# Kernel tuning notes

Measured on AMD Instinct MI355X. Metric: run time of the kernel, lower is better.

The kernel has to match this reference:

```python
"""Hybrid bidirectional encoder trunk: DEPTH pre-norm residual layers, each with one
parallel-head-group token mixer (differential attention | LongNet-style dilated
sliding-window attention | multi-head latent attention) followed by a gated MLP with
a centred depthwise convolution, then a final RMSNorm.

Inputs : x (BATCH, SEQ, D_MODEL) float32 plus per-layer parameters stacked on a
         leading DEPTH axis.
Output : (BATCH, SEQ, D_MODEL).
"""
import math
import jax, jax.numpy as jnp
from jax import lax
import numpy as np

D_MODEL = 1024
BATCH = 16
SEQ = 2048
DEPTH = 4

D_MIX = D_MODEL
A_HEADS = 4
A_QK_DIM = 32
A_V_DIM = 64
B_HEADS = 4
B_DIM = 64
B_CONFIGS = ((128, 1), (512, 4), (2048, 16))
B_BLOCK = 64
C_HEADS = 8
C_NOPE = 64
C_ROPE = 32
C_V = 64
C_Q_RANK = 256
C_KV_RANK = 128
ROPE_BASE = 10000.0
D_FF = 2816
CONV_W = 3
Q_BLOCK = 128
EPS = 1e-6
NEG = -1e30

A_Q_COLS = A_HEADS * 2 * A_QK_DIM
A_K_COLS = A_HEADS * 2 * A_QK_DIM
A_V_COLS = A_HEADS * A_V_DIM
B_COLS = B_HEADS * B_DIM
IN_SPLITS = (A_Q_COLS, A_K_COLS, A_V_COLS, B_COLS, B_COLS, B_COLS,
             C_Q_RANK, C_KV_RANK, C_ROPE)
N_IN = sum(IN_SPLITS)


def _alibi_slopes():
    n = A_HEADS + B_HEADS
    s = (2.0 ** (-8.0 * np.arange(1, n + 1) / n)).astype(np.float32)
    return jnp.asarray(s[0::2]), jnp.asarray(s[1::2])


def _rmsnorm(x, g):
    xf = x.astype(jnp.float32)
    y = xf * lax.rsqrt(jnp.mean(xf * xf, axis=-1, keepdims=True) + EPS)
    return (y * g.astype(jnp.float32)).astype(x.dtype)


def _heads(t, n_heads):
    b, s, _ = t.shape
    return t.reshape(b, s, n_heads, -1).transpose(0, 2, 1, 3)


def _merge_heads(t):
    b, h, s, d = t.shape
    return t.transpose(0, 2, 1, 3).reshape(b, s, h * d)


def _rope(t, cos, sin):
    half = t.shape[-1] // 2
    t1 = t[..., :half].astype(jnp.float32)
    t2 = t[..., half:].astype(jnp.float32)
    return jnp.concatenate([t1 * cos - t2 * sin, t2 * cos + t1 * sin], axis=-1).astype(t.dtype)


def _sweep_queries(block_fn, qs):
    b, h, s, _ = qs[0].shape
    nq = s // Q_BLOCK
    blocks = tuple(q.reshape(b, h, nq, Q_BLOCK, q.shape[-1]).transpose(2, 0, 1, 3, 4) for q in qs)
    out = lax.map(lambda a: block_fn(a[0], *a[1]), (jnp.arange(nq), blocks))
    return out.transpose(1, 2, 0, 3, 4).reshape(b, h, s, -1)


def _diff_attention(q1, q2, k1, k2, v, lam, slopes):
    s_len = k1.shape[2]
    scale = A_QK_DIM ** -0.5
    kpos = jnp.arange(s_len)

    def block(i, qb1, qb2):
        qpos = i * Q_BLOCK + jnp.arange(Q_BLOCK)
        dist = jnp.abs(qpos[:, None] - kpos[None, :]).astype(jnp.float32)
        bias = -slopes[:, None, None] * dist
        s1 = jnp.einsum('bhqd,bhkd->bhqk', qb1, k1).astype(jnp.float32) * scale + bias
        s2 = jnp.einsum('bhqd,bhkd->bhqk', qb2, k2).astype(jnp.float32) * scale + bias
        p = jax.nn.softmax(s1, axis=-1) - lam * jax.nn.softmax(s2, axis=-1)
        return jnp.einsum('bhqk,bhkd->bhqd', p.astype(v.dtype), v)

    return _sweep_queries(block, (q1, q2))


def _dilated_branch(q, k, v, window, dil, slopes):
    """Each query t attends to t + dil*j, |j| <= window/(2*dil), keys gathered by stride.
    Returns the branch output (B,H,S,D) and its log softmax denominator (B,H,S)."""
    b, h, s_len, d = q.shape
    half = window // (2 * dil)
    L = s_len // dil
    nb = -(-L // B_BLOCK)
    lp = nb * B_BLOCK
    scale = d ** -0.5

    def to_sub(t):
        t = t.reshape(b, h, L, dil, d).transpose(0, 1, 3, 2, 4)
        return jnp.pad(t, ((0, 0), (0, 0), (0, 0), (0, lp - L), (0, 0)))

    def band(t):
        tb = t.reshape(b, h, dil, nb, B_BLOCK, d)
        tb = jnp.pad(tb, ((0, 0), (0, 0), (0, 0), (1, 1), (0, 0), (0, 0)))
        return jnp.concatenate([tb[:, :, :, :-2], tb[:, :, :, 1:-1], tb[:, :, :, 2:]], axis=4)

    qb = to_sub(q).reshape(b, h, dil, nb, B_BLOCK, d)
    kb = band(to_sub(k))
    vb = band(to_sub(v))
    sc = jnp.einsum('bhrnqd,bhrnkd->bhrnqk', qb, kb).astype(jnp.float32) * scale
    a_idx = jnp.arange(B_BLOCK)
    c_idx = jnp.arange(3 * B_BLOCK)
    rel = c_idx[None, :] - B_BLOCK - a_idx[:, None]
    kidx = (jnp.arange(nb)[:, None, None] - 1) * B_BLOCK + c_idx[None, None, :]
    valid = (jnp.abs(rel) <= half)[None] & (kidx >= 0) & (kidx < L)
    dist = (dil * jnp.abs(rel)).astype(jnp.float32)
    bias = -slopes[:, None, None, None, None] * dist
    sc = jnp.where(valid, sc + bias, NEG)
    m = jnp.max(sc, axis=-1, keepdims=True)
    p = jnp.exp(sc - m)
    den = jnp.sum(p, axis=-1, keepdims=True)
    o = jnp.einsum('bhrnqk,bhrnkd->bhrnqd', (p / den).astype(v.dtype), vb)
    lse = (m + jnp.log(den))[..., 0]
    o = o.reshape(b, h, dil, lp, d)[:, :, :, :L].transpose(0, 1, 3, 2, 4).reshape(b, h, s_len, d)
    lse = lse.reshape(b, h, dil, lp)[:, :, :, :L].transpose(0, 1, 3, 2).reshape(b, h, s_len)
    return o, lse


def _dilated_attention(q, k, v, slopes):
    outs, lses = [], []
    for window, dil in B_CONFIGS:
        o, lse = _dilated_branch(q, k, v, window, dil, slopes)
        outs.append(o)
        lses.append(lse)
    w = jax.nn.softmax(jnp.stack(lses, axis=0), axis=0)
    o = jnp.sum(w[..., None] * jnp.stack(outs, axis=0).astype(jnp.float32), axis=0)
    return o.astype(q.dtype)


def _mla_attention(q_nope, q_rope, k_nope, k_rope, v):
    scale = (C_NOPE + C_ROPE) ** -0.5

    def block(i, qn, qr):
        s = (jnp.einsum('bhqd,bhkd->bhqk', qn, k_nope)
             + jnp.einsum('bhqr,bkr->bhqk', qr, k_rope)).astype(jnp.float32) * scale
        p = jax.nn.softmax(s, axis=-1)
        return jnp.einsum('bhqk,bhkd->bhqd', p.astype(v.dtype), v)

    return _sweep_queries(block, (q_nope, q_rope))


def setup_inputs(seed: int = 0) -> dict:
    key = jax.random.key(seed)
    ks = jax.random.split(key, 20)
    f32 = jnp.float32

    def nrm(k, shape, scale):
        return jax.random.normal(k, shape, f32) * scale

    def gain(k, shape):
        return 1.0 + 0.01 * jax.random.normal(k, shape, f32)

    return {
        "x": jax.random.normal(ks[0], (BATCH, SEQ, D_MODEL), f32),
        "w_in": nrm(ks[1], (DEPTH, D_MODEL, N_IN), D_MODEL ** -0.5),
        "g_attn": gain(ks[2], (DEPTH, D_MODEL)),
        "a_lq1": nrm(ks[3], (DEPTH, A_QK_DIM), 0.1),
        "a_lk1": nrm(ks[4], (DEPTH, A_QK_DIM), 0.1),
        "a_lq2": nrm(ks[5], (DEPTH, A_QK_DIM), 0.1),
        "a_lk2": nrm(ks[6], (DEPTH, A_QK_DIM), 0.1),
        "a_subln": gain(ks[7], (DEPTH, A_V_DIM)),
        "c_g_q": gain(ks[8], (DEPTH, C_Q_RANK)),
        "c_w_uq": nrm(ks[9], (DEPTH, C_Q_RANK, C_HEADS * (C_NOPE + C_ROPE)), C_Q_RANK ** -0.5),
        "c_g_kv": gain(ks[10], (DEPTH, C_KV_RANK)),
        "c_w_ukv": nrm(ks[11], (DEPTH, C_KV_RANK, C_HEADS * (C_NOPE + C_V)), C_KV_RANK ** -0.5),
        "w_out": nrm(ks[12], (DEPTH, D_MIX, D_MODEL), D_MIX ** -0.5),
        "g_ffn": gain(ks[13], (DEPTH, D_MODEL)),
        "w_up": nrm(ks[14], (DEPTH, D_MODEL, 2 * D_FF), D_MODEL ** -0.5),
        "conv_w": nrm(ks[15], (DEPTH, CONV_W, 2 * D_FF), CONV_W ** -0.5),
        "conv_b": nrm(ks[16], (DEPTH, 2 * D_FF), 0.01),
        "w_down": nrm(ks[17], (DEPTH, D_FF, D_MODEL), D_FF ** -0.5),
        "g_final": gain(ks[18], (D_MODEL,)),
    }


def reference(x, w_in, g_attn, a_lq1, a_lk1, a_lq2, a_lk2, a_subln, c_g_q, c_w_uq,
              c_g_kv, c_w_ukv, w_out, g_ffn, w_up, conv_w, conv_b, w_down, g_final):
    b, s_len, _ = x.shape
    slopes_a, slopes_b = _alibi_slopes()
    pos = jnp.arange(s_len, dtype=jnp.float32)
    inv_freq = ROPE_BASE ** (-jnp.arange(0, C_ROPE, 2, dtype=jnp.float32) / C_ROPE)
    ang = pos[:, None] * inv_freq[None, :]
    cos, sin = jnp.cos(ang), jnp.sin(ang)
    split_idx = [int(i) for i in np.cumsum(IN_SPLITS)[:-1]]

    for l in range(DEPTH):
        h = _rmsnorm(x, g_attn[l])
        proj = h @ w_in[l]
        a_q, a_k, a_v, b_q, b_k, b_v, c_q, c_kv, c_kr = jnp.split(proj, split_idx, axis=-1)

        a_q = a_q.reshape(b, s_len, A_HEADS, 2, A_QK_DIM).transpose(0, 2, 3, 1, 4)
        a_k = a_k.reshape(b, s_len, A_HEADS, 2, A_QK_DIM).transpose(0, 2, 3, 1, 4)
        lam_init = 0.8 - 0.6 * math.exp(-0.3 * l)
        lam = (jnp.exp(jnp.sum(a_lq1[l].astype(jnp.float32) * a_lk1[l].astype(jnp.float32)))
               - jnp.exp(jnp.sum(a_lq2[l].astype(jnp.float32) * a_lk2[l].astype(jnp.float32)))
               + lam_init)
        a_o = _diff_attention(a_q[:, :, 0], a_q[:, :, 1], a_k[:, :, 0], a_k[:, :, 1],
                              _heads(a_v, A_HEADS), lam, slopes_a)
        a_o = _rmsnorm(a_o, a_subln[l]) * (1.0 - lam_init)
        a_out = _merge_heads(a_o)

        b_o = _dilated_attention(_heads(b_q, B_HEADS), _heads(b_k, B_HEADS),
                                 _heads(b_v, B_HEADS), slopes_b)
        b_out = _merge_heads(b_o)

        cq = _rmsnorm(c_q, c_g_q[l]) @ c_w_uq[l]
        cq = cq.reshape(b, s_len, C_HEADS, C_NOPE + C_ROPE)
        q_nope = cq[..., :C_NOPE].transpose(0, 2, 1, 3)
        q_rope = _rope(cq[..., C_NOPE:], cos[:, None, :], sin[:, None, :]).transpose(0, 2, 1, 3)
        ckv = (_rmsnorm(c_kv, c_g_kv[l]) @ c_w_ukv[l]).reshape(b, s_len, C_HEADS, C_NOPE + C_V)
        k_nope = ckv[..., :C_NOPE].transpose(0, 2, 1, 3)
        c_v = ckv[..., C_NOPE:].transpose(0, 2, 1, 3)
        k_rope = _rope(c_kr, cos, sin)
        c_out = _merge_heads(_mla_attention(q_nope, q_rope, k_nope, k_rope, c_v))

        mix = jnp.concatenate([a_out, b_out, c_out], axis=-1)
        x = x + mix @ w_out[l]

        h = _rmsnorm(x, g_ffn[l])
        u = h @ w_up[l]
        up = jnp.pad(u, ((0, 0), (1, 1), (0, 0)))
        cw = conv_w[l]
        u = up[:, :-2] * cw[0] + up[:, 1:-1] * cw[1] + up[:, 2:] * cw[2] + conv_b[l]
        gate, val = u[..., :D_FF], u[..., D_FF:]
        x = x + (jax.nn.silu(gate) * val) @ w_down[l]

    return _rmsnorm(x, g_final)
```

## Files before the change

kernel.hip:

```cpp
#include <hip/hip_runtime.h>
#include <hip/hip_cooperative_groups.h>
#include <cstdint>
#include <cstdio>
namespace cg = cooperative_groups;

#define LAS __attribute__((address_space(3)))
typedef unsigned short bf16_t;
typedef short bf16x8 __attribute__((ext_vector_type(8)));
typedef short s16x4 __attribute__((ext_vector_type(4)));
typedef float f32x4 __attribute__((ext_vector_type(4)));
typedef float f32x2 __attribute__((ext_vector_type(2)));
typedef float f32x16 __attribute__((ext_vector_type(16)));
typedef unsigned u32x4 __attribute__((ext_vector_type(4)));
typedef unsigned u32x2 __attribute__((ext_vector_type(2)));
typedef __bf16 bf16x2_t __attribute__((ext_vector_type(2)));

constexpr int T_TOK = 32768, SEQ = 2048, DM = 1024, DEPTH = 4;
constexpr int NPROJ = 2048, NIN = 1952, DFF = 2816, NUP = 5632;
constexpr int NCQ = 768, NCKV = 1024;
constexpr float EPS = 1e-6f;
constexpr float LOG2E = 1.4426950408889634f;

constexpr size_t MiB = 1u << 20;
constexpr size_t WS_BAR = 0, WS_BAR_BYTES = 16384;
constexpr size_t WS_LAM = 512 * 1024;
constexpr size_t WS_COS = 576 * 1024, WS_SIN = 704 * 1024;
constexpr size_t WS_W = 1 * MiB;
constexpr size_t W_IN = 0, W_OUT = W_IN + (size_t)NPROJ * DM * 2, W_UP = W_OUT + (size_t)DM * DM * 2, W_DOWN = W_UP + (size_t)NUP * DM * 2,
                 W_UQ = W_DOWN + (size_t)DM * DFF * 2, W_UKV = W_UQ + (size_t)NCQ * 256 * 2, W_LAYER = W_UKV + (size_t)NCKV * 128 * 2;
static_assert(W_LAYER * DEPTH <= 93 * MiB, "weights");
constexpr size_t WS_XB = 94 * MiB, WS_PROJ = 158 * MiB, WS_CQ = 286 * MiB, WS_CKV = 334 * MiB, WS_MIX = 398 * MiB;
constexpr size_t WS_SSQA = 462 * MiB, WS_SSQB = 464 * MiB, WS_SSQQ = 466 * MiB, WS_SSQKV = 467 * MiB, WS_END = 468 * MiB;
constexpr size_t WS_ACT = 158 * MiB, WS_UBND = 334 * MiB;
static_assert(WS_ACT + (size_t)T_TOK * DFF * 2 <= WS_UBND && WS_UBND + (size_t)512 * 4 * NUP * 2 <= WS_MIX, "overlay");

constexpr int LDS_BYTES = 147456;
#ifndef MK_SKIP
#define MK_SKIP 0
#endif
#ifndef MK_DUP_PRO
#define MK_DUP_PRO 1
#endif
#ifndef MK_DUP_SYNC
#define MK_DUP_SYNC 1
#endif
#ifndef MK_DUP_UP
#define MK_DUP_UP 1
#endif
#ifndef MK_DUP_IN
#define MK_DUP_IN 1
#endif
#ifndef MK_DUP_AB
#define MK_DUP_AB 1
#endif
#ifndef MK_DUP_C
#define MK_DUP_C 1
#endif

struct Params {
    const float* x; const float* w_in; const float* g_attn; const float* a_lq1; const float* a_lk1; const float* a_lq2; const float* a_lk2;
    const float* a_subln; const float* c_g_q; const float* c_w_uq; const float* c_g_kv; const float* c_w_ukv; const float* w_out; const float* g_ffn;
    const float* w_up; const float* conv_w; const float* conv_b; const float* w_down; const float* g_final;
    float* out; unsigned char* ws;
};

__device__ __forceinline__ unsigned cvtpk(float lo, float hi) { f32x2 v = {lo, hi}; bf16x2_t b = __builtin_convertvector(v, bf16x2_t); return __builtin_bit_cast(unsigned, b); }
__device__ __forceinline__ float bf2f(unsigned short b) { return __uint_as_float((unsigned)b << 16); }
__device__ __forceinline__ float wave_sum(float v) {
#pragma unroll
    for (int o = 1; o < 64; o <<= 1) v += __shfl_xor(v, o);
    return v;
}
__device__ __forceinline__ float ld_agent(const float* p) { return __hip_atomic_load(p, __ATOMIC_RELAXED, __HIP_MEMORY_SCOPE_AGENT); }
template <int NS> __device__ __forceinline__ float ssq_sum(const float* p) {
    float t = 0.f;
#pragma unroll
    for (int i = 0; i < NS / 4; ++i) { const f32x4 v = *(const f32x4*)(p + 4 * i); t += (v[0] + v[1]) + (v[2] + v[3]); }
// ... 147 lines not shown
                    }
                    if (u.pn == 7 && bj == 1 && wc == 0) { const int pos = row & (SEQ - 1); rope8(v0, v1, cost + pos * 16, sint + pos * 16, fq); }
                    u32x4 w; w.x = cvtpk(v0[0], v0[1]); w.y = cvtpk(v0[2], v0[3]); w.z = cvtpk(v1[0], v1[1]); w.w = cvtpk(v1[2], v1[3]);
                    *(u32x4*)(rowp + bj * 128) = w;
                }
                asm volatile("" ::: "memory");
            }
    }
};
template <bool ROPE, int NS> struct EpiMla {
    static constexpr bool PERM = true;
    bf16_t* O; int ldc; const float* ssq; float inv_n; const float* cost; const float* sint;
    __device__ __forceinline__ void operator()(AccRef acc, const Unit& u, int wr, int wc, int fr, int fq) const {
        const int row0 = u.pm * 256 + wr * 64 + fr, col0 = u.pn * 256 + wc * 32 + 8 * fq;
#pragma unroll
        for (int ai = 0; ai < 2; ++ai)
#pragma unroll
            for (int m = 0; m < 4; ++m) {
                const int row = row0 + ai * 128 + m * 16;
                const float rs = rsqrtf(ssq_sum<NS>(ssq + (size_t)row * NS) * inv_n + EPS);
                bf16_t* rowp = O + (size_t)row * ldc + col0;
#pragma unroll
                for (int bj = 0; bj < 2; ++bj) {
                    f32x4 v0 = acc[ai][bj][m][0] * rs, v1 = acc[ai][bj][m][1] * rs;
                    if (ROPE) { const int g32 = u.pn * 8 + bj * 4 + wc; if (g32 % 3 == 2) { const int pos = row & (SEQ - 1); rope8(v0, v1, cost + pos * 16, sint + pos * 16, fq); } }
                    u32x4 w; w.x = cvtpk(v0[0], v0[1]); w.y = cvtpk(v0[2], v0[3]); w.z = cvtpk(v1[0], v1[1]); w.w = cvtpk(v1[2], v1[3]);
                    *(u32x4*)(rowp + bj * 128) = w;
                }
                asm volatile("" ::: "memory");
            }
    }
};
struct EpiResid {
    static constexpr bool PERM = false;
    float* X; bf16_t* XB; float* ssq;
    __device__ __forceinline__ void operator()(AccRef acc, const Unit& u, int wr, int wc, int fr, int fq) const {
        const int row0 = u.pm * 256 + wr * 64 + fr, col0 = u.pn * 256 + wc * 32 + 4 * fq;
#pragma unroll
        for (int ai = 0; ai < 2; ++ai)
#pragma unroll
            for (int m = 0; m < 4; ++m) {
                const int row = row0 + ai * 128 + m * 16; const size_t off = (size_t)row * DM + col0; float s = 0.f;
#pragma unroll
                for (int bj = 0; bj < 2; ++bj)
#pragma unroll
                    for (int n = 0; n < 2; ++n) {
                        const f32x4 xo = *(const f32x4*)(X + off + bj * 128 + n * 16);
                        const f32x4 xn = xo + acc[ai][bj][m][n];
                        *(f32x4*)(X + off + bj * 128 + n * 16) = xn;
                        u32x2 w; w.x = cvtpk(xn[0], xn[1]); w.y = cvtpk(xn[2], xn[3]);
                        *(u32x2*)(XB + off + bj * 128 + n * 16) = w;
                        s += (xn[0] * xn[0] + xn[1] * xn[1]) + (xn[2] * xn[2] + xn[3] * xn[3]);
                    }
                s += __shfl_xor(s, 16); s += __shfl_xor(s, 32);
                if (fq == 0) ssq[(size_t)row * 16 + u.pn * 4 + wc] = s;
            }
    }
};
template <int CTRL> __device__ __forceinline__ float dpp_rot(float v) { return __int_as_float(__builtin_amdgcn_update_dpp(__float_as_int(v), __float_as_int(v), CTRL, 0xf, 0xf, false)); }
struct EpiUp {
    static constexpr bool PERM = true;
    bf16_t* ACT; bf16_t* UB; const float* ssqx; const float* cw; const float* cb;
    __device__ __forceinline__ void operator()(AccRef acc, const Unit& u, int wr, int wc, int fr, int fq) const {
        const int row0 = u.pm * 256 + wr * 64 + fr, gcol = u.pn * 128 + wc * 32 + 8 * fq;
#pragma unroll
        for (int ai = 0; ai < 2; ++ai) {
#pragma unroll
            for (int m = 0; m < 4; ++m) {
                const float rs = rsqrtf(ssq_sum<16>(ssqx + (size_t)(row0 + ai * 128 + m * 16) * 16) * (1.0f / DM) + EPS);
#pragma unroll
                for (int bj = 0; bj < 2; ++bj) { acc[ai][bj][m][0] = acc[ai][bj][m][0] * rs; acc[ai][bj][m][1] = acc[ai][bj][m][1] * rs; }
            }
            asm volatile("" ::: "memory");
            const int chunk = u.pm * 4 + ai * 2 + wr;
#pragma unroll
            for (int e = 0; e < 2; ++e) {
                const int m = e ? 3 : 0;
                const bool mine = e ? (fr >= 14) : (fr <= 1);
                const int slot = e ? (fr - 12) : fr;
                if (mine) {
#pragma unroll
                    for (int bj = 0; bj < 2; ++bj) {
                        const f32x4 v0 = acc[ai][bj][m][0], v1 = acc[ai][bj][m][1];
                        u32x4 w; w.x = cvtpk(v0[0], v0[1]); w.y = cvtpk(v0[2], v0[3]); w.z = cvtpk(v1[0], v1[1]); w.w = cvtpk(v1[2], v1[3]);
                        *(u32x4*)(UB + ((size_t)chunk * 4 + slot) * NUP + bj * DFF + gcol) = w;
                    }
                }
            }
// ... 12 lines not shown
#pragma unroll
                        for (int m = 0; m < 4; ++m) { pg[m] = dpp_rot<0x121>(acc[ai][0][m][n][i]); ng[m] = dpp_rot<0x12F>(acc[ai][0][m][n][i]); }
#pragma unroll
                        for (int m = 0; m < 4; ++m) {
                            const float gp = (fr == 0) ? (m ? pg[m - 1] : 0.f) : pg[m], gn = (fr == 15) ? (m < 3 ? ng[m + 1] : 0.f) : ng[m];
                            const float t = g0 * gp + g1 * acc[ai][0][m][n][i] + g2 * gn + gb;
                            gt[m] = t * fast_rcp(1.f + fast_exp2(-LOG2E * t));
                        }
                    }
                    asm volatile("" : "+v"(gt[0]), "+v"(gt[1]), "+v"(gt[2]), "+v"(gt[3]));
                    {
                        float pv[4], nv[4];
#pragma unroll
                        for (int m = 0; m < 4; ++m) { pv[m] = dpp_rot<0x121>(acc[ai][1][m][n][i]); nv[m] = dpp_rot<0x12F>(acc[ai][1][m][n][i]); }
#pragma unroll
                        for (int m = 0; m < 4; ++m) {
                            const float vp = (fr == 0) ? (m ? pv[m - 1] : 0.f) : pv[m], vn = (fr == 15) ? (m < 3 ? nv[m + 1] : 0.f) : nv[m];
                            const float vl = h0 * vp + h1 * acc[ai][1][m][n][i] + h2 * vn + hb;
                            const float rv = gt[m] * vl;
                            if (i & 1) wpk[m][i >> 1] = cvtpk(rlo[m], rv); else rlo[m] = rv;
                        }
                    }
                    asm volatile("" ::: "memory");
                }
#pragma unroll
                for (int m = 0; m < 4; ++m) { u32x2 w; w.x = wpk[m][0]; w.y = wpk[m][1];
                    *(u32x2*)(ACT + (size_t)(row0 + ai * 128 + m * 16) * DFF + gcol + 4 * n) = w; }
                asm volatile("" ::: "memory");
            }
        }
    }
};

constexpr int AT_BUF = 20480, AT_V = 12288, AT_TAB = 2 * AT_BUF;
__device__ __forceinline__ float xmax(float a) { auto rr = __builtin_amdgcn_permlane32_swap(__float_as_uint(a), __float_as_uint(a), false, false); return fmaxf(__uint_as_float(rr[0]), __uint_as_float(rr[1])); }
__device__ __forceinline__ float xsum(float a) { auto rr = __builtin_amdgcn_permlane32_swap(__float_as_uint(a), __float_as_uint(a), false, false); return __uint_as_float(rr[0]) + __uint_as_float(rr[1]); }
typedef short v4i16_t __attribute__((ext_vector_type(4)));
__device__ __forceinline__ s16x4 vtr(const LAS unsigned char* p) { return __builtin_bit_cast(s16x4, __builtin_amdgcn_ds_read_tr16_b64_v4i16((LAS v4i16_t*)p)); }

template <int MODE>
__device__ __forceinline__ void attn_unit(LAS unsigned char* lds, const Params& P, int layer, int b, int h, int qb) {
    constexpr int NMAP = (MODE == 1) ? 2 : 1, ND0 = (MODE == 0) ? 6 : (MODE == 1 ? 2 : 4);
    int tid = threadIdx.x; asm volatile("" : "+v"(tid));
    const int lane = tid & 63, r32 = lane & 31, hi = lane >> 5, wave = __builtin_amdgcn_readfirstlane(tid >> 6);
    const bf16_t* proj = (const bf16_t*)(P.ws + WS_PROJ); const bf16_t* cq = (const bf16_t*)(P.ws + WS_CQ); const bf16_t* ckv = (const bf16_t*)(P.ws + WS_CKV);
    bf16_t* mix = (bf16_t*)(P.ws + WS_MIX);
    const size_t rowbase = (size_t)b * SEQ; const int q0 = qb * 256;
    const bf16_t *Qp, *Kp, *Vp; int qpitch, kpitch, vpitch, ocol; float c;
    if (MODE == 0) { Qp = cq + h * 96; qpitch = NCQ; Kp = ckv + h * 128; kpitch = NCKV; Vp = ckv + h * 128 + 64; vpitch = NCKV; ocol = 512 + h * 64; c = 0.10206207261596577f * LOG2E; }
    else if (MODE == 1) { Qp = proj + h * 64; qpitch = NPROJ; Kp = proj + 256 + h * 64; kpitch = NPROJ; Vp = proj + 512 + h * 64; vpitch = NPROJ; ocol = h * 64; c = 0.17677669529663687f * LOG2E; }
    else { Qp = proj + 768 + h * 64; qpitch = NPROJ; Kp = proj + 1024 + h * 64; kpitch = NPROJ; Vp = proj + 1280 + h * 64; vpitch = NPROJ; ocol = 256 + h * 64; c = 0.125f * LOG2E; }
    int kt0 = 0, kt1 = SEQ / 64;
    if (MODE == 2) { kt0 = (q0 - 1024) / 64; if (kt0 < 0) kt0 = 0; kt1 = (q0 + 256 + 1024) / 64; if (kt1 > SEQ / 64) kt1 = SEQ / 64; }
    LAS float* tab = (LAS float*)(lds + AT_TAB);
    if (MODE != 0) {
        const float slope = (MODE == 1) ? exp2f(-(float)(2 * h + 1)) : exp2f(-(float)(2 * h + 2));
        for (int j = tid; j < 4096; j += 512) {
            const int d = (j > 2047) ? (j - 2047) : (2047 - j);
            float v = -slope * LOG2E * (float)d;
            if (MODE == 2) {
                const int mult = (d <= 64 ? 1 : 0) + (((d & 3) == 0 && d <= 256) ? 1 : 0) + (((d & 15) == 0 && d <= 1024) ? 1 : 0);
                v = (mult == 0) ? -1e30f : (mult == 1 ? v : (mult == 2 ? v + 1.0f : v + 1.5849625007211562f));
            }
            tab[j] = v;
        }
    }
    const int qpos = q0 + wave * 32 + r32;
    bf16x8 qf[NMAP][ND0];
    {
        const bf16_t* qrow = Qp + (rowbase + qpos) * qpitch + hi * 8;
#pragma unroll
        for (int mp = 0; mp < NMAP; ++mp)
#pragma unroll
            for (int d0 = 0; d0 < ND0; ++d0) qf[mp][d0] = *(const bf16x8*)(qrow + mp * 32 + d0 * 16);
    }
    u32x4 kreg, kreg2 = (u32x4){0u, 0u, 0u, 0u}, vreg;
#define AT_GLOAD(kt) do { const size_t r_ = rowbase + (size_t)(kt) * 64; \
        kreg = *(const u32x4*)(Kp + (r_ + lane) * kpitch + wave * 8); \
        if (MODE == 0 && wave < 4) kreg2 = *(const u32x4*)(proj + (r_ + lane) * NPROJ + 1920 + wave * 8); \
        vreg = *(const u32x4*)(Vp + (r_ + 16 * (wave & 3) + (lane >> 2)) * vpitch + (wave >> 2) * 32 + (lane & 3) * 8); } while (0)
#define AT_LSTORE(buf) do { LAS unsigned char* d_ = lds + (buf) * AT_BUF; \
        *(LAS u32x4*)(d_ + wave * 1024 + lane * 16) = kreg; \
        if (MODE == 0 && wave < 4) *(LAS u32x4*)(d_ + (8 + wave) * 1024 + lane * 16) = kreg2; \
        *(LAS u32x4*)(d_ + AT_V + wave * 1024 + lane * 16) = vreg; } while (0)
    float mrun[NMAP], lrun[NMAP]; f32x16 o[NMAP][2];
#pragma unroll
    for (int mp = 0; mp < NMAP; ++mp) { mrun[mp] = -1e20f; lrun[mp] = 0.f; o[mp][0] = f32x16{}; o[mp][1] = f32x16{}; }
    AT_GLOAD(kt0); AT_LSTORE(0);
    __syncthreads();
    const int vlane = ((lane >> 4) & 1) * 32 + (lane & 3) * 8 + (4 * hi + ((lane & 15) >> 2)) * 64;
    for (int kt = kt0; kt < kt1; ++kt) {
        const int buf = (kt - kt0) & 1;
        if (kt + 1 < kt1) AT_GLOAD(kt + 1);
        const LAS unsigned char* kb = lds + buf * AT_BUF;
        const LAS unsigned char* vb = kb + AT_V + vlane;
#pragma unroll
        for (int hf = 0; hf < 2; ++hf) {
            bf16x8 pw[NMAP][2];
#pragma unroll
            for (int mp = 0; mp < NMAP; ++mp) {
                f32x16 s0 = f32x16{};
#pragma unroll
                for (int d0 = 0; d0 < ND0; ++d0) {
                    const int ch = (mp * ND0 + d0) * 2;
                    const bf16x8 ka0 = *(const LAS bf16x8*)(kb + (ch + hi) * 1024 + hf * 512 + r32 * 16);
                    s0 = __builtin_amdgcn_mfma_f32_32x32x16_bf16(ka0, qf[mp][d0], s0, 0, 0, 0);
                }
                float rm = -3e38f;
                if (MODE != 0) {
                    if (mp) asm volatile("" ::: "memory");
                    const LAS float* tp = tab + (kt * 64 + hf * 32 + 4 * hi - qpos + 2047);
#pragma unroll
                    for (int r = 0; r < 16; ++r) { s0[r] = s0[r] * c + tp[(r & 3) + 8 * (r >> 2)]; rm = fmaxf(rm, s0[r]); }
                } else {
#pragma unroll
                    for (int r = 0; r < 16; ++r) { s0[r] *= c; rm = fmaxf(rm, s0[r]); }
                }
                rm = xmax(rm);
                const float mn = fmaxf(mrun[mp], rm);
                if (__any(mn > mrun[mp])) {
                    const float al = fast_exp2(mrun[mp] - mn); lrun[mp] *= al;
#pragma unroll
                    for (int r = 0; r < 16; ++r) { o[mp][0][r] *= al; o[mp][1][r] *= al; }
                    mrun[mp] = mn;
                }
                float ls = 0.f;
#pragma unroll
                for (int r = 0; r < 16; ++r) { s0[r] = fast_exp2(s0[r] - mn); ls += s0[r]; }
                lrun[mp] += ls;
                u32x4 w;
                w.x = cvtpk(s0[0], s0[1]); w.y = cvtpk(s0[2], s0[3]); w.z = cvtpk(s0[4], s0[5]); w.w = cvtpk(s0[6], s0[7]); pw[mp][0] = __builtin_bit_cast(bf16x8, w);
                w.x = cvtpk(s0[8], s0[9]); w.y = cvtpk(s0[10], s0[11]); w.z = cvtpk(s0[12], s0[13]); w.w = cvtpk(s0[14], s0[15]); pw[mp][1] = __builtin_bit_cast(bf16x8, w);
            }
#pragma unroll
            for (int dv = 0; dv < 2; ++dv)
#pragma unroll
                for (int k2 = 0; k2 < 2; ++k2) {
                    const int ks = 2 * hf + k2;
                    const s16x4 lo = vtr(vb + dv * 4096 + ks * 1024), hh = vtr(vb + dv * 4096 + ks * 1024 + 512);
                    const bf16x8 vf = (bf16x8){lo[0], lo[1], lo[2], lo[3], hh[0], hh[1], hh[2], hh[3]};
#pragma unroll
                    for (int mp = 0; mp < NMAP; ++mp) o[mp][dv] = __builtin_amdgcn_mfma_f32_32x32x16_bf16(vf, pw[mp][k2], o[mp][dv], 0, 0, 0);
                }
        }
        if (kt + 1 < kt1) AT_LSTORE(buf ^ 1);
        __syncthreads();
    }
#undef AT_GLOAD
#undef AT_LSTORE
    bf16_t* orow = mix + (rowbase + qpos) * DM + ocol + 4 * hi;
    if (MODE != 1) {
        const float inv = 1.f / xsum(lrun[0]);
#pragma unroll
        for (int d = 0; d < 2; ++d)
#pragma unroll
            for (int g = 0; g < 4; ++g) {
                u32x2 w; w.x = cvtpk(o[0][d][4 * g] * inv, o[0][d][4 * g + 1] * inv); w.y = cvtpk(o[0][d][4 * g + 2] * inv, o[0][d][4 * g + 3] * inv);
                *(u32x2*)(orow + 32 * d + 8 * g) = w;
            }
    } else {
        const float lam = __hip_atomic_load((const float*)(P.ws + WS_LAM) + layer, __ATOMIC_RELAXED, __HIP_MEMORY_SCOPE_AGENT);
        const float lam_init = 0.8f - 0.6f * expf(-0.3f * (float)layer);
        const float i1 = 1.f / xsum(lrun[0]), i2 = lam / xsum(lrun[NMAP - 1]);
        float ss = 0.f;
#pragma unroll
        for (int d = 0; d < 2; ++d)
#pragma unroll
            for (int r = 0; r < 16; ++r) { const float v = o[0][d][r] * i1 - o[NMAP - 1][d][r] * i2; o[0][d][r] = v; ss += v * v; }
        ss = xsum(ss);
        const float sc = rsqrtf(ss * (1.0f / 64.0f) + EPS) * (1.f - lam_init);
        const float* gn = P.a_subln + layer * 64 + 4 * hi;
#pragma unroll
        for (int d = 0; d < 2; ++d)
#pragma unroll
            for (int g = 0; g < 4; ++g) {
                const f32x4 gv = *(const f32x4*)(gn + 32 * d + 8 * g);
                u32x2 w; w.x = cvtpk(o[0][d][4 * g] * sc * gv[0], o[0][d][4 * g + 1] * sc * gv[1]); w.y = cvtpk(o[0][d][4 * g + 2] * sc * gv[2], o[0][d][4 * g + 3] * sc * gv[3]);
                *(u32x2*)(orow + 32 * d + 8 * g) = w;
            }
    }
// ... 3 lines not shown
#pragma unroll 8
    for (int i = 0; i < 32; ++i) { const int kk = 2 * i + (lane >> 5);
        float v = 0.f; if (n0_src >= 0) { v = W[(size_t)(k0 + kk) * Nsrc + n0_src + (lane & 31)]; if (g) v *= g[k0 + kk]; }
        scr[kk * 33 + (lane & 31)] = v; }
    asm volatile("s_waitcnt lgkmcnt(0)" ::: "memory");
    const int c = lane & 7;
#pragma unroll
    for (int j = 0; j < 4; ++j) { const int n = (lane >> 3) + 8 * j; const LAS float* s = scr + (8 * c) * 33 + n;
        u32x4 o; o.x = cvtpk(s[0 * 33], s[1 * 33]); o.y = cvtpk(s[2 * 33], s[3 * 33]); o.z = cvtpk(s[4 * 33], s[5 * 33]); o.w = cvtpk(s[6 * 33], s[7 * 33]);
        *(u32x4*)(WT + (size_t)(n0_dst + n) * K + k0 + 8 * c) = o; }
    asm volatile("s_waitcnt lgkmcnt(0)" ::: "memory");
}

__device__ __forceinline__ void zero_f32(float* p, int n) { for (int i = blockIdx.x * 512 + threadIdx.x; i < n; i += gridDim.x * 512) p[i] = 0.f; }

__device__ __forceinline__ void prologue(const Params& P, LAS unsigned char* lds) {
    const int tid = threadIdx.x, lane = tid & 63, wave = tid >> 6;
    const int gw = blockIdx.x * 8 + wave, NGW = gridDim.x * 8;
    LAS float* scr = (LAS float*)(lds + wave * 16384);
    constexpr int I_IN = 16 * 64, I_OUT = 16 * 32, I_UP = 16 * 176, I_DN = 44 * 32, I_UQ = 4 * 24, I_UKV = 2 * 32, I_L = I_IN + I_OUT + I_UP + I_DN + I_UQ + I_UKV;
    for (int it = gw; it < I_L * DEPTH; it += NGW) {
        const int l = it / I_L; int r = it % I_L;
        unsigned char* wl = P.ws + WS_W + (size_t)l * W_LAYER;
        if (r < I_IN) { const int kb = r / 64, nb = r % 64; transpose_item(P.w_in + (size_t)l * DM * NIN, DM, NIN, P.g_attn + l * DM, (bf16_t*)(wl + W_IN), nb * 32, nb < 61 ? nb * 32 : -1, kb * 64, scr, lane); continue; } r -= I_IN;
        if (r < I_OUT) { const int kb = r / 32, nb = r % 32; transpose_item(P.w_out + (size_t)l * DM * DM, DM, DM, nullptr, (bf16_t*)(wl + W_OUT), nb * 32, nb * 32, kb * 64, scr, lane); continue; } r -= I_OUT;
        if (r < I_UP) { const int kb = r / 176, nb = r % 176; const int nd = nb * 32, pn = nd >> 8, wi = nd & 255, src = (wi >> 7) * DFF + pn * 128 + (wi & 127);
            transpose_item(P.w_up + (size_t)l * DM * NUP, DM, NUP, P.g_ffn + l * DM, (bf16_t*)(wl + W_UP), nd, src, kb * 64, scr, lane); continue; } r -= I_UP;
        if (r < I_DN) { const int kb = r / 32, nb = r % 32; transpose_item(P.w_down + (size_t)l * DFF * DM, DFF, DM, nullptr, (bf16_t*)(wl + W_DOWN), nb * 32, nb * 32, kb * 64, scr, lane); continue; } r -= I_DN;
        if (r < I_UQ) { const int kb = r / 24, nb = r % 24; transpose_item(P.c_w_uq + (size_t)l * 256 * NCQ, 256, NCQ, P.c_g_q + l * 256, (bf16_t*)(wl + W_UQ), nb * 32, nb * 32, kb * 64, scr, lane); continue; } r -= I_UQ;
        { const int kb = r / 32, nb = r % 32; transpose_item(P.c_w_ukv + (size_t)l * 128 * NCKV, 128, NCKV, P.c_g_kv + l * 128, (bf16_t*)(wl + W_UKV), nb * 32, nb * 32, kb * 64, scr, lane); }
    }
    float* ssqA = (float*)(P.ws + WS_SSQA); bf16_t* xb = (bf16_t*)(P.ws + WS_XB);
    for (int m = gw; m < T_TOK; m += NGW) {
        const f32x4* xr = (const f32x4*)(P.x + (size_t)m * DM) + lane; f32x4* orow = (f32x4*)(P.out + (size_t)m * DM) + lane; u32x2* brow = (u32x2*)(xb + (size_t)m * DM) + lane;
        float s = 0.f;
#pragma unroll
        for (int j = 0; j < 4; ++j) { const f32x4 v = xr[64 * j]; orow[64 * j] = v; u32x2 w; w.x = cvtpk(v[0], v[1]); w.y = cvtpk(v[2], v[3]); brow[64 * j] = w; s += (v[0] * v[0] + v[1] * v[1]) + (v[2] * v[2] + v[3] * v[3]); }
        s = wave_sum(s);
        if (lane < 16) ssqA[(size_t)m * 16 + lane] = lane ? 0.f : s;
    }
    float* cost = (float*)(P.ws + WS_COS); float* sint = (float*)(P.ws + WS_SIN);
    for (int i = blockIdx.x * 512 + tid; i < SEQ * 16; i += gridDim.x * 512) {
        const int pos = i >> 4, j = i & 15; const float inv = exp2f(-(float)j * (13.287712379549449f / 16.0f)); const float ang = (float)pos * inv;
        cost[i] = cosf(ang); sint[i] = sinf(ang);
    }
    if (blockIdx.x == 0 && tid < DEPTH) {
        float d1 = 0.f, d2 = 0.f;
        for (int j = 0; j < 32; ++j) { d1 += P.a_lq1[tid * 32 + j] * P.a_lk1[tid * 32 + j]; d2 += P.a_lq2[tid * 32 + j] * P.a_lk2[tid * 32 + j]; }
        ((float*)(P.ws + WS_LAM))[tid] = expf(d1) - expf(d2) + (0.8f - 0.6f * expf(-0.3f * (float)tid));
    }
}

__device__ __forceinline__ void ffn_fixup(const Params& P, int layer) {
    const bf16_t* UB = (const bf16_t*)(P.ws + WS_UBND); bf16_t* ACT = (bf16_t*)(P.ws + WS_ACT);
    const float* cw = P.conv_w + (size_t)layer * 3 * NUP; const float* cb = P.conv_b + (size_t)layer * NUP;
    constexpr int CG = DFF / 8;
    for (int it = blockIdx.x * 512 + threadIdx.x; it < 512 * 2 * CG; it += gridDim.x * 512) {
        const int cgi = it % CG, e = (it / CG) & 1, chunk = it / (2 * CG), col = cgi * 8;
        const bf16_t *up, *mid, *dn; bool zu = false, zd = false;
        if (e == 0) { zu = (chunk % 32) == 0; up = UB + ((size_t)(zu ? chunk : chunk - 1) * 4 + 3) * NUP; mid = UB + ((size_t)chunk * 4 + 0) * NUP; dn = UB + ((size_t)chunk * 4 + 1) * NUP; }
        else { zd = (chunk % 32) == 31; up = UB + ((size_t)chunk * 4 + 2) * NUP; mid = UB + ((size_t)chunk * 4 + 3) * NUP; dn = UB + ((size_t)(zd ? chunk : chunk + 1) * 4 + 0) * NUP; }
        const float fu = zu ? 0.f : 1.f, fd = zd ? 0.f : 1.f;
        float res[8];
        bf16_t ug[8], mg[8], dg[8], uv[8], mv[8], dv[8];
        *(u32x4*)ug = *(const u32x4*)(up + col); *(u32x4*)mg = *(const u32x4*)(mid + col); *(u32x4*)dg = *(const u32x4*)(dn + col);
        *(u32x4*)uv = *(const u32x4*)(up + DFF + col); *(u32x4*)mv = *(const u32x4*)(mid + DFF + col); *(u32x4*)dv = *(const u32x4*)(dn + DFF + col);
#pragma unroll
        for (int k = 0; k < 8; ++k) {
            const int cg_ = col + k, cv_ = DFF + col + k;
            const float gt = cw[cg_] * bf2f(ug[k]) * fu + cw[NUP + cg_] * bf2f(mg[k]) + cw[2 * NUP + cg_] * bf2f(dg[k]) * fd + cb[cg_];
// ... 67 lines not shown
    __syncthreads();
}

__global__ void __launch_bounds__(512, 2) fwd_megakernel(Params P) {
    extern __shared__ __attribute__((aligned(16))) unsigned char lds_raw[];
    LAS unsigned char* lds = (LAS unsigned char*)lds_raw;
    cg::grid_group grid = cg::this_grid();
#define GRID_SYNC() do { asm volatile("s_waitcnt vmcnt(0) lgkmcnt(0)" ::: "memory"); __syncthreads(); grid.sync(); \
        __builtin_amdgcn_fence(__ATOMIC_ACQUIRE, "agent"); asm volatile("s_waitcnt vmcnt(0)" ::: "memory"); GRID_SYNC2(); } while (0)
#if MK_DUP_SYNC > 1
#define GRID_SYNC2() do { grid.sync(); __builtin_amdgcn_fence(__ATOMIC_ACQUIRE, "agent"); asm volatile("s_waitcnt vmcnt(0)" ::: "memory"); } while (0)
#else
#define GRID_SYNC2() do {} while (0)
#endif
    unsigned char* ws = P.ws;
    float* ssqA = (float*)(ws + WS_SSQA); float* ssqB = (float*)(ws + WS_SSQB); float* ssqQ = (float*)(ws + WS_SSQQ); float* ssqKV = (float*)(ws + WS_SSQKV);
    const float* cost = (const float*)(ws + WS_COS); const float* sint = (const float*)(ws + WS_SIN);
    bf16_t* xb = (bf16_t*)(ws + WS_XB); bf16_t* proj = (bf16_t*)(ws + WS_PROJ); bf16_t* cq = (bf16_t*)(ws + WS_CQ); bf16_t* ckv = (bf16_t*)(ws + WS_CKV);
    bf16_t* mix = (bf16_t*)(ws + WS_MIX); bf16_t* act = (bf16_t*)(ws + WS_ACT); bf16_t* ubnd = (bf16_t*)(ws + WS_UBND);

    volatile LAS unsigned* bst = (volatile LAS unsigned*)(lds + 131072 + 64);
    if (threadIdx.x < 2) bst[threadIdx.x] = 0u;
    __syncthreads();
    const XcdBarrier xbar = xcd_barrier_post((unsigned*)(ws + WS_BAR), bst);
    prologue(P, lds);
#if MK_DUP_PRO > 1
    volatile LAS unsigned* bst = (volatile LAS unsigned*)(lds + 131072 + 64);
    if (threadIdx.x < 2) bst[threadIdx.x] = 0u;
    __syncthreads();
    const XcdBarrier xbar = xcd_barrier_post((unsigned*)(ws + WS_BAR), bst);
    prologue(P, lds);
#endif
    GRID_SYNC();
    for (int l = 0; l < DEPTH; ++l) {
        const unsigned char* wl = ws + WS_W + (size_t)l * W_LAYER;
#if !(MK_SKIP & 1)
        { pg8::Gemm g{xb, (const bf16_t*)(wl + W_IN), T_TOK, NPROJ, DM, DM}; EpiProj E{proj, ssqA, ssqQ, ssqKV, cost, sint}; pg8::gemm_phase(lds, g, E); }
#if MK_DUP_IN > 1
        { pg8::Gemm g{xb, (const bf16_t*)(wl + W_IN), T_TOK, NPROJ, DM, DM}; EpiProj E{proj, ssqA, ssqQ, ssqKV, cost, sint}; pg8::gemm_phase(lds, g, E); }
#endif
#endif
        xcd_barrier(xbar);
#if !(MK_SKIP & 2)
        { pg8::Gemm g{proj + 1536, (const bf16_t*)(wl + W_UQ), T_TOK, NCQ, 256, NPROJ}; EpiMla<true, 8> E{cq, NCQ, ssqQ, 1.0f / 256.0f, cost, sint}; pg8::gemm_phase(lds, g, E); }
        { pg8::Gemm g{proj + 1792, (const bf16_t*)(wl + W_UKV), T_TOK, NCKV, 128, NPROJ}; EpiMla<false, 4> E{ckv, NCKV, ssqKV, 1.0f / 128.0f, cost, sint}; pg8::gemm_phase(lds, g, E); }
#endif
#if !(MK_SKIP & 4)
        for (int rep_ = 0; rep_ < MK_DUP_AB; ++rep_)
        for (int u = blockIdx.x; u < 1024; u += gridDim.x) {
            if (u < 512) { attn_unit<1>(lds, P, l, u >> 5, (u >> 3) & 3, u & 7); }
            else { const int v = u - 512; int qb = v & 7; if (v >= 256) qb = (qb + 4) & 7; attn_unit<2>(lds, P, l, (v >> 5) & 15, (v >> 3) & 3, qb); }
        }
#endif
        xcd_barrier(xbar);
#if !(MK_SKIP & 8)
        for (int rep_ = 0; rep_ < MK_DUP_C; ++rep_)
        for (int u = blockIdx.x; u < 1024; u += gridDim.x) attn_unit<0>(lds, P, l, u >> 6, (u >> 3) & 7, u & 7);
#endif
        xcd_barrier(xbar);
#if !(MK_SKIP & 16)
        { pg8::Gemm g{mix, (const bf16_t*)(wl + W_OUT), T_TOK, DM, DM, DM}; EpiResid E{P.out, xb, ssqB}; pg8::gemm_phase(lds, g, E); }
#endif
        xcd_barrier(xbar);
#if !(MK_SKIP & 32)
        { pg8::Gemm g{xb, (const bf16_t*)(wl + W_UP), T_TOK, NUP, DM, DM}; EpiUp E{act, ubnd, ssqB, P.conv_w + (size_t)l * 3 * NUP, P.conv_b + (size_t)l * NUP}; pg8::gemm_phase(lds, g, E); }
#if MK_DUP_UP > 1
        { pg8::Gemm g{xb, (const bf16_t*)(wl + W_UP), T_TOK, NUP, DM, DM}; EpiUp E{act, ubnd, ssqB, P.conv_w + (size_t)l * 3 * NUP, P.conv_b + (size_t)l * NUP}; pg8::gemm_phase(lds, g, E); }
#endif
#endif
        xcd_barrier(xbar);
        ffn_fixup(P, l);
        xcd_barrier(xbar);
#if !(MK_SKIP & 64)
        { pg8::Gemm g{act, (const bf16_t*)(wl + W_DOWN), T_TOK, DM, DFF, DFF}; EpiResid E{P.out, xb, ssqA}; pg8::gemm_phase(lds, g, E); }
#endif
        xcd_barrier(xbar);
    }
    for (int i = blockIdx.x * 512 + threadIdx.x; i < T_TOK * (DM / 4); i += gridDim.x * 512) {
        const int row = i >> 8, c4 = i & 255;
        const float rs = rsqrtf(ssq_sum<16>(ssqA + (size_t)row * 16) * (1.0f / DM) + EPS);
        f32x4 v = ((f32x4*)P.out)[i]; const f32x4 gv = ((const f32x4*)P.g_final)[c4];
        v = v * rs * gv; ((f32x4*)P.out)[i] = v;
    }
}

extern "C" void kernel_launch(void* const* d_in, const int* in_sizes, int n_in, void* d_out, int out_size, void* d_ws, size_t ws_size, hipStream_t stream) {
    static int grid_blocks = 0;
    if (!grid_blocks) {
        if (n_in != 19 || ws_size < WS_END) { fprintf(stderr, "kernel_launch: unexpected n_in %d / ws %zu\n", n_in, ws_size); grid_blocks = -1; return; }
        int dev = 0, cus = 0, per_cu = 0;
        hipGetDevice(&dev);
        hipDeviceGetAttribute(&cus, hipDeviceAttributeMultiprocessorCount, dev);
        hipFuncSetAttribute((const void*)fwd_megakernel, hipFuncAttributeMaxDynamicSharedMemorySize, LDS_BYTES);
        hipOccupancyMaxActiveBlocksPerMultiprocessor(&per_cu, (const void*)fwd_megakernel, 512, LDS_BYTES);
        if (per_cu < 1) { fprintf(stderr, "kernel_launch: occupancy query says %d blocks/CU\n", per_cu); per_cu = 1; }
        grid_blocks = cus * per_cu;
    }
    if (grid_blocks < 0) return;
    Params p{};
    const float** f = (const float**)&p;
    for (int i = 0; i < 19; ++i) f[i] = (const float*)d_in[i];
    p.out = (float*)d_out; p.ws = (unsigned char*)d_ws;
    (void)hipMemsetAsync((char*)d_ws + WS_BAR, 0, WS_BAR_BYTES, stream);
    void* args[] = {&p};
    hipError_t e = hipLaunchCooperativeKernel((const void*)fwd_megakernel, dim3(grid_blocks), dim3(512), args, LDS_BYTES, stream);
    if (e != hipSuccess) fprintf(stderr, "cooperative launch failed: %s (grid %d)\n", hipGetErrorString(e), grid_blocks);
}
```

Measured before the change: 7.031 ms.

## Keep residual stream in bf16, triple-buffer attention K/V, prefetch LDS fragments

The fp32 residual copy in the output buffer is dropped. Residual epilogues now read and update only the bf16 stream, and the final norm reads from it. This removes fp32 read/write traffic in two GEMM epilogues per layer, at the cost of accumulating the residual in bf16, which loses precision across layers. The attention inner loop moves to three LDS buffers with a two-tile-ahead global prefetch, loads K/V fragments into registers ahead of use, and folds the softmax scale into an fma. New debug macros for duplicating phases and barriers are also added and are off by default.

```diff
diff --git a/kernel.hip b/kernel.hip
--- a/kernel.hip
+++ b/kernel.hip
@@ -43,6 +43,12 @@
 #endif
 #ifndef MK_DUP_SYNC
 #define MK_DUP_SYNC 1
+#endif
+#ifndef MK_DUP_MLA
+#define MK_DUP_MLA 1
+#endif
+#ifndef MK_DUP_BAR
+#define MK_DUP_BAR 1
 #endif
 #ifndef MK_DUP_UP
 #define MK_DUP_UP 1
@@ -256,28 +262,29 @@
     }
 };
 struct EpiResid {
-    static constexpr bool PERM = false;
-    float* X; bf16_t* XB; float* ssq;
+    static constexpr bool PERM = true;
+    bf16_t* XB; float* ssq;
     __device__ __forceinline__ void operator()(AccRef acc, const Unit& u, int wr, int wc, int fr, int fq) const {
-        const int row0 = u.pm * 256 + wr * 64 + fr, col0 = u.pn * 256 + wc * 32 + 4 * fq;
+        const int row0 = u.pm * 256 + wr * 64 + fr, col0 = u.pn * 256 + wc * 32 + 8 * fq;
 #pragma unroll
         for (int ai = 0; ai < 2; ++ai)
 #pragma unroll
             for (int m = 0; m < 4; ++m) {
-                const int row = row0 + ai * 128 + m * 16; const size_t off = (size_t)row * DM + col0; float s = 0.f;
-#pragma unroll
-                for (int bj = 0; bj < 2; ++bj)
-#pragma unroll
-                    for (int n = 0; n < 2; ++n) {
-                        const f32x4 xo = *(const f32x4*)(X + off + bj * 128 + n * 16);
-                        const f32x4 xn = xo + acc[ai][bj][m][n];
-                        *(f32x4*)(X + off + bj * 128 + n * 16) = xn;
-                        u32x2 w; w.x = cvtpk(xn[0], xn[1]); w.y = cvtpk(xn[2], xn[3]);
-                        *(u32x2*)(XB + off + bj * 128 + n * 16) = w;
-                        s += (xn[0] * xn[0] + xn[1] * xn[1]) + (xn[2] * xn[2] + xn[3] * xn[3]);
-                    }
+                const int row = row0 + ai * 128 + m * 16; bf16_t* rowp = XB + (size_t)row * DM + col0; float s = 0.f;
+#pragma unroll
+                for (int bj = 0; bj < 2; ++bj) {
+                    const u32x4 xo = *(const u32x4*)(rowp + bj * 128);
+                    float v[8];
+#pragma unroll
+                    for (int k = 0; k < 4; ++k) { v[2 * k] = __uint_as_float(xo[k] << 16) + acc[ai][bj][m][k >> 1][(2 * k) & 3]; v[2 * k + 1] = __uint_as_float(xo[k] & 0xffff0000u) + acc[ai][bj][m][k >> 1][(2 * k + 1) & 3]; }
+#pragma unroll
+                    for (int k = 0; k < 8; ++k) s += v[k] * v[k];
+                    u32x4 w; w.x = cvtpk(v[0], v[1]); w.y = cvtpk(v[2], v[3]); w.z = cvtpk(v[4], v[5]); w.w = cvtpk(v[6], v[7]);
+                    *(u32x4*)(rowp + bj * 128) = w;
+                }
                 s += __shfl_xor(s, 16); s += __shfl_xor(s, 32);
                 if (fq == 0) ssq[(size_t)row * 16 + u.pn * 4 + wc] = s;
+                asm volatile("" ::: "memory");
             }
     }
 };
@@ -356,7 +363,7 @@
     }
 };
 
-constexpr int AT_BUF = 20480, AT_V = 12288, AT_TAB = 2 * AT_BUF;
+constexpr int AT_BUF = 20480, AT_V = 12288, AT_TAB = 3 * AT_BUF;
 __device__ __forceinline__ float xmax(float a) { auto rr = __builtin_amdgcn_permlane32_swap(__float_as_uint(a), __float_as_uint(a), false, false); return fmaxf(__uint_as_float(rr[0]), __uint_as_float(rr[1])); }
 __device__ __forceinline__ float xsum(float a) { auto rr = __builtin_amdgcn_permlane32_swap(__float_as_uint(a), __float_as_uint(a), false, false); return __uint_as_float(rr[0]) + __uint_as_float(rr[1]); }
 typedef short v4i16_t __attribute__((ext_vector_type(4)));
@@ -410,38 +417,55 @@
     float mrun[NMAP], lrun[NMAP]; f32x16 o[NMAP][2];
 #pragma unroll
     for (int mp = 0; mp < NMAP; ++mp) { mrun[mp] = -1e20f; lrun[mp] = 0.f; o[mp][0] = f32x16{}; o[mp][1] = f32x16{}; }
+    constexpr int NK = NMAP * ND0;
+    bf16x8 kf[NK]; s16x4 vlo[4], vhi[4];
+#define AT_KLOAD(bufbase, hf) do { _Pragma("unroll") for (int j_ = 0; j_ < NK; ++j_) kf[j_] = *(const LAS bf16x8*)((bufbase) + (2 * j_ + hi) * 1024 + (hf) * 512 + r32 * 16); } while (0)
+#define AT_VLOAD(bufbase, hf) do { _Pragma("unroll") for (int dv_ = 0; dv_ < 2; ++dv_) _Pragma("unroll") for (int k2_ = 0; k2_ < 2; ++k2_) { \
+        vlo[dv_ * 2 + k2_] = vtr((bufbase) + AT_V + vlane + dv_ * 4096 + (2 * (hf) + k2_) * 1024); vhi[dv_ * 2 + k2_] = vtr((bufbase) + AT_V + vlane + dv_ * 4096 + (2 * (hf) + k2_) * 1024 + 512); } } while (0)
+    const int vlane = ((lane >> 4) & 1) * 32 + (lane & 3) * 8 + (4 * hi + ((lane & 15) >> 2)) * 64;
     AT_GLOAD(kt0); AT_LSTORE(0);
+    if (kt0 + 1 < kt1) { AT_GLOAD(kt0 + 1); AT_LSTORE(1); }
     __syncthreads();
-    const int vlane = ((lane >> 4) & 1) * 32 + (lane & 3) * 8 + (4 * hi + ((lane & 15) >> 2)) * 64;
+    AT_KLOAD(lds, 0);
+    int bcur = 0;
     for (int kt = kt0; kt < kt1; ++kt) {
-        const int buf = (kt - kt0) & 1;
-        if (kt + 1 < kt1) AT_GLOAD(kt + 1);
-        const LAS unsigned char* kb = lds + buf * AT_BUF;
-        const LAS unsigned char* vb = kb + AT_V + vlane;
+        const int bnx = (bcur == 2) ? 0 : bcur + 1, bn2 = (bnx == 2) ? 0 : bnx + 1;
+        const LAS unsigned char* cur = lds + bcur * AT_BUF;
+        const LAS unsigned char* nxt = lds + bnx * AT_BUF;
+        if (kt + 2 < kt1) AT_GLOAD(kt + 2);
 #pragma unroll
         for (int hf = 0; hf < 2; ++hf) {
+            f32x16 sc[NMAP];
+#pragma unroll
+            for (int mp = 0; mp < NMAP; ++mp) {
+                sc[mp] = f32x16{};
+#pragma unroll
+                for (int d0 = 0; d0 < ND0; ++d0) sc[mp] = __builtin_amdgcn_mfma_f32_32x32x16_bf16(kf[mp * ND0 + d0], qf[mp][d0], sc[mp], 0, 0, 0);
+            }
+            __builtin_amdgcn_sched_barrier(0);
+            AT_VLOAD(cur, hf);
+            if (hf == 0) AT_KLOAD(cur, 1); else if (kt + 1 < kt1) AT_KLOAD(nxt, 0);
+            __builtin_amdgcn_sched_barrier(0);
             bf16x8 pw[NMAP][2];
 #pragma unroll
             for (int mp = 0; mp < NMAP; ++mp) {
-                f32x16 s0 = f32x16{};
-#pragma unroll
-                for (int d0 = 0; d0 < ND0; ++d0) {
-                    const int ch = (mp * ND0 + d0) * 2;
-                    const bf16x8 ka0 = *(const LAS bf16x8*)(kb + (ch + hi) * 1024 + hf * 512 + r32 * 16);
-                    s0 = __builtin_amdgcn_mfma_f32_32x32x16_bf16(ka0, qf[mp][d0], s0, 0, 0, 0);
-                }
-                float rm = -3e38f;
+                f32x16& s0 = sc[mp];
+                float mn;
                 if (MODE != 0) {
                     if (mp) asm volatile("" ::: "memory");
                     const LAS float* tp = tab + (kt * 64 + hf * 32 + 4 * hi - qpos + 2047);
+                    float rm = -3e38f;
 #pragma unroll
                     for (int r = 0; r < 16; ++r) { s0[r] = s0[r] * c + tp[(r & 3) + 8 * (r >> 2)]; rm = fmaxf(rm, s0[r]); }
+                    rm = xmax(rm);
+                    mn = fmaxf(mrun[mp], rm);
                 } else {
-#pragma unroll
-                    for (int r = 0; r < 16; ++r) { s0[r] *= c; rm = fmaxf(rm, s0[r]); }
-                }
-                rm = xmax(rm);
-                const float mn = fmaxf(mrun[mp], rm);
+                    float rm = -3e38f;
+#pragma unroll
+                    for (int r = 0; r < 16; ++r) rm = fmaxf(rm, s0[r]);
+                    rm = xmax(rm);
+                    mn = fmaxf(mrun[mp], rm * c);
+                }
                 if (__any(mn > mrun[mp])) {
                     const float al = fast_exp2(mrun[mp] - mn); lrun[mp] *= al;
 #pragma unroll
@@ -449,8 +473,14 @@
                     mrun[mp] = mn;
                 }
                 float ls = 0.f;
-#pragma unroll
-                for (int r = 0; r < 16; ++r) { s0[r] = fast_exp2(s0[r] - mn); ls += s0[r]; }
+                if (MODE != 0) {
+#pragma unroll
+                    for (int r = 0; r < 16; ++r) { s0[r] = fast_exp2(s0[r] - mn); ls += s0[r]; }
+                } else {
+                    const float nm = -mn;
+#pragma unroll
+                    for (int r = 0; r < 16; ++r) { s0[r] = fast_exp2(__builtin_fmaf(s0[r], c, nm)); ls += s0[r]; }
+                }
                 lrun[mp] += ls;
                 u32x4 w;
                 w.x = cvtpk(s0[0], s0[1]); w.y = cvtpk(s0[2], s0[3]); w.z = cvtpk(s0[4], s0[5]); w.w = cvtpk(s0[6], s0[7]); pw[mp][0] = __builtin_bit_cast(bf16x8, w);
@@ -460,16 +490,18 @@
             for (int dv = 0; dv < 2; ++dv)
 #pragma unroll
                 for (int k2 = 0; k2 < 2; ++k2) {
-                    const int ks = 2 * hf + k2;
-                    const s16x4 lo = vtr(vb + dv * 4096 + ks * 1024), hh = vtr(vb + dv * 4096 + ks * 1024 + 512);
+                    const s16x4 lo = vlo[dv * 2 + k2], hh = vhi[dv * 2 + k2];
                     const bf16x8 vf = (bf16x8){lo[0], lo[1], lo[2], lo[3], hh[0], hh[1], hh[2], hh[3]};
 #pragma unroll
                     for (int mp = 0; mp < NMAP; ++mp) o[mp][dv] = __builtin_amdgcn_mfma_f32_32x32x16_bf16(vf, pw[mp][k2], o[mp][dv], 0, 0, 0);
                 }
         }
-        if (kt + 1 < kt1) AT_LSTORE(buf ^ 1);
+        if (kt + 2 < kt1) AT_LSTORE(bn2);
         __syncthreads();
-    }
+        bcur = bnx;
+    }
+#undef AT_KLOAD
+#undef AT_VLOAD
 #undef AT_GLOAD
 #undef AT_LSTORE
     bf16_t* orow = mix + (rowbase + qpos) * DM + ocol + 4 * hi;
@@ -539,10 +571,10 @@
     }
     float* ssqA = (float*)(P.ws + WS_SSQA); bf16_t* xb = (bf16_t*)(P.ws + WS_XB);
     for (int m = gw; m < T_TOK; m += NGW) {
-        const f32x4* xr = (const f32x4*)(P.x + (size_t)m * DM) + lane; f32x4* orow = (f32x4*)(P.out + (size_t)m * DM) + lane; u32x2* brow = (u32x2*)(xb + (size_t)m * DM) + lane;
+        const f32x4* xr = (const f32x4*)(P.x + (size_t)m * DM) + lane; u32x2* brow = (u32x2*)(xb + (size_t)m * DM) + lane;
         float s = 0.f;
 #pragma unroll
-        for (int j = 0; j < 4; ++j) { const f32x4 v = xr[64 * j]; orow[64 * j] = v; u32x2 w; w.x = cvtpk(v[0], v[1]); w.y = cvtpk(v[2], v[3]); brow[64 * j] = w; s += (v[0] * v[0] + v[1] * v[1]) + (v[2] * v[2] + v[3] * v[3]); }
+        for (int j = 0; j < 4; ++j) { const f32x4 v = xr[64 * j]; u32x2 w; w.x = cvtpk(v[0], v[1]); w.y = cvtpk(v[2], v[3]); brow[64 * j] = w; s += (v[0] * v[0] + v[1] * v[1]) + (v[2] * v[2] + v[3] * v[3]); }
         s = wave_sum(s);
         if (lane < 16) ssqA[(size_t)m * 16 + lane] = lane ? 0.f : s;
     }
@@ -676,6 +708,11 @@
     prologue(P, lds);
 #endif
     GRID_SYNC();
+#if MK_DUP_BAR > 1
+#define XBAR() do { xcd_barrier(xbar); xcd_barrier(xbar); } while (0)
+#else
+#define XBAR() xcd_barrier(xbar)
+#endif
     for (int l = 0; l < DEPTH; ++l) {
         const unsigned char* wl = ws + WS_W + (size_t)l * W_LAYER;
 #if !(MK_SKIP & 1)
@@ -684,10 +721,14 @@
         { pg8::Gemm g{xb, (const bf16_t*)(wl + W_IN), T_TOK, NPROJ, DM, DM}; EpiProj E{proj, ssqA, ssqQ, ssqKV, cost, sint}; pg8::gemm_phase(lds, g, E); }
 #endif
 #endif
-        xcd_barrier(xbar);
+        XBAR();
 #if !(MK_SKIP & 2)
         { pg8::Gemm g{proj + 1536, (const bf16_t*)(wl + W_UQ), T_TOK, NCQ, 256, NPROJ}; EpiMla<true, 8> E{cq, NCQ, ssqQ, 1.0f / 256.0f, cost, sint}; pg8::gemm_phase(lds, g, E); }
         { pg8::Gemm g{proj + 1792, (const bf16_t*)(wl + W_UKV), T_TOK, NCKV, 128, NPROJ}; EpiMla<false, 4> E{ckv, NCKV, ssqKV, 1.0f / 128.0f, cost, sint}; pg8::gemm_phase(lds, g, E); }
+#if MK_DUP_MLA > 1
+        { pg8::Gemm g{proj + 1536, (const bf16_t*)(wl + W_UQ), T_TOK, NCQ, 256, NPROJ}; EpiMla<true, 8> E{cq, NCQ, ssqQ, 1.0f / 256.0f, cost, sint}; pg8::gemm_phase(lds, g, E); }
+        { pg8::Gemm g{proj + 1792, (const bf16_t*)(wl + W_UKV), T_TOK, NCKV, 128, NPROJ}; EpiMla<false, 4> E{ckv, NCKV, ssqKV, 1.0f / 128.0f, cost, sint}; pg8::gemm_phase(lds, g, E); }
+#endif
 #endif
 #if !(MK_SKIP & 4)
         for (int rep_ = 0; rep_ < MK_DUP_AB; ++rep_)
@@ -696,35 +737,36 @@
             else { const int v = u - 512; int qb = v & 7; if (v >= 256) qb = (qb + 4) & 7; attn_unit<2>(lds, P, l, (v >> 5) & 15, (v >> 3) & 3, qb); }
         }
 #endif
-        xcd_barrier(xbar);
+        XBAR();
 #if !(MK_SKIP & 8)
         for (int rep_ = 0; rep_ < MK_DUP_C; ++rep_)
         for (int u = blockIdx.x; u < 1024; u += gridDim.x) attn_unit<0>(lds, P, l, u >> 6, (u >> 3) & 7, u & 7);
 #endif
-        xcd_barrier(xbar);
+        XBAR();
 #if !(MK_SKIP & 16)
-        { pg8::Gemm g{mix, (const bf16_t*)(wl + W_OUT), T_TOK, DM, DM, DM}; EpiResid E{P.out, xb, ssqB}; pg8::gemm_phase(lds, g, E); }
-#endif
-        xcd_barrier(xbar);
+        { pg8::Gemm g{mix, (const bf16_t*)(wl + W_OUT), T_TOK, DM, DM, DM}; EpiResid E{xb, ssqB}; pg8::gemm_phase(lds, g, E); }
+#endif
+        XBAR();
 #if !(MK_SKIP & 32)
         { pg8::Gemm g{xb, (const bf16_t*)(wl + W_UP), T_TOK, NUP, DM, DM}; EpiUp E{act, ubnd, ssqB, P.conv_w + (size_t)l * 3 * NUP, P.conv_b + (size_t)l * NUP}; pg8::gemm_phase(lds, g, E); }
 #if MK_DUP_UP > 1
         { pg8::Gemm g{xb, (const bf16_t*)(wl + W_UP), T_TOK, NUP, DM, DM}; EpiUp E{act, ubnd, ssqB, P.conv_w + (size_t)l * 3 * NUP, P.conv_b + (size_t)l * NUP}; pg8::gemm_phase(lds, g, E); }
 #endif
 #endif
-        xcd_barrier(xbar);
+        XBAR();
         ffn_fixup(P, l);
-        xcd_barrier(xbar);
+        XBAR();
 #if !(MK_SKIP & 64)
-        { pg8::Gemm g{act, (const bf16_t*)(wl + W_DOWN), T_TOK, DM, DFF, DFF}; EpiResid E{P.out, xb, ssqA}; pg8::gemm_phase(lds, g, E); }
-#endif
-        xcd_barrier(xbar);
+        { pg8::Gemm g{act, (const bf16_t*)(wl + W_DOWN), T_TOK, DM, DFF, DFF}; EpiResid E{xb, ssqA}; pg8::gemm_phase(lds, g, E); }
+#endif
+        XBAR();
     }
     for (int i = blockIdx.x * 512 + threadIdx.x; i < T_TOK * (DM / 4); i += gridDim.x * 512) {
         const int row = i >> 8, c4 = i & 255;
         const float rs = rsqrtf(ssq_sum<16>(ssqA + (size_t)row * 16) * (1.0f / DM) + EPS);
-        f32x4 v = ((f32x4*)P.out)[i]; const f32x4 gv = ((const f32x4*)P.g_final)[c4];
-        v = v * rs * gv; ((f32x4*)P.out)[i] = v;
+        const u32x2 xv = ((const u32x2*)xb)[i]; const f32x4 gv = ((const f32x4*)P.g_final)[c4];
+        f32x4 v; v[0] = __uint_as_float(xv.x << 16); v[1] = __uint_as_float(xv.x & 0xffff0000u); v[2] = __uint_as_float(xv.y << 16); v[3] = __uint_as_float(xv.y & 0xffff0000u);
+        ((f32x4*)P.out)[i] = v * rs * gv;
     }
 }
 
```

After: 6.467 ms. 8.0% less time.
